# Kernel optimization log

Hardware: AMD Instinct MI355X
Metric: run time of the kernel (lower is better)

Reference implementation:

```python
import math
import jax
import jax.numpy as jnp
from jax import lax

D_MODEL = 1024
BATCH = 2
SEQ = 8192
DEPTH = 4

GRID_W = 64
CTX_LEN = 256
D_MIX = D_MODEL
W_GROUP = D_MIX // 4
EPS = 1e-6
CONV_W = 3
ROPE_BASE = 10000.0

ML_HEADS = 4
ML_DH = W_GROUP // ML_HEADS
ML_CHUNK = 64

MLA_HEADS = 4
MLA_NOPE = 64
MLA_ROPE = 32
MLA_V = W_GROUP // MLA_HEADS
MLA_Q_LORA = 256
MLA_KV_LORA = 128
ATTN_BLOCK = 128

SSD_HEADDIM = 64
SSD_HEADS = W_GROUP // SSD_HEADDIM
SSD_GROUPS = 2
SSD_STATE = 128
SSD_CHUNK = 64

S5_GROUP = 16
S5_NGROUPS = W_GROUP // S5_GROUP
S5_STATE = 64

D_FF = 2816

ML_COLS = 4 * W_GROUP + 4 * ML_HEADS
MLA_COLS = MLA_Q_LORA + MLA_KV_LORA + MLA_ROPE
SSD_COLS = 2 * W_GROUP + 2 * SSD_GROUPS * SSD_STATE + 2 * SSD_HEADS
S5_COLS = W_GROUP
P_IN = ML_COLS + MLA_COLS + SSD_COLS + S5_COLS
SPLIT_IN = (ML_COLS, ML_COLS + MLA_COLS, ML_COLS + MLA_COLS + SSD_COLS)


def rmsnorm(x, g):
    x32 = x.astype(jnp.float32)
    y = x32 * lax.rsqrt(jnp.mean(x32 * x32, axis=-1, keepdims=True) + EPS)
    return (y * g.astype(jnp.float32)).astype(x.dtype)


def modulate(h, shift, scale):
    return h * (1 + scale) + shift


def dwconv(x, w, b=None):
    pad = (CONV_W - 1) // 2
    y = lax.conv_general_dilated(x, w[:, None, :].astype(x.dtype), window_strides=(1,),
                                 padding=((pad, pad),), dimension_numbers=('NWC', 'WIO', 'NWC'),
                                 feature_group_count=x.shape[-1])
    return y if b is None else y + b


def axial_rope_tables(n_tokens, dim):
    rows = n_tokens // GRID_W
    row = jnp.broadcast_to(jnp.arange(rows)[:, None], (rows, GRID_W)).reshape(-1).astype(jnp.float32)
    col = jnp.broadcast_to(jnp.arange(GRID_W)[None, :], (rows, GRID_W)).reshape(-1).astype(jnp.float32)
    n_freq = dim // 4
    inv = ROPE_BASE ** (-jnp.arange(n_freq, dtype=jnp.float32) / n_freq)
    ang = jnp.concatenate([row[:, None] * inv, col[:, None] * inv], axis=-1)
    return jnp.cos(ang), jnp.sin(ang)


def apply_rope(x, cos, sin):
    x1, x2 = jnp.split(x.astype(jnp.float32), 2, axis=-1)
    cs, sn = cos[:, None, :], sin[:, None, :]
    return jnp.concatenate([x1 * cs - x2 * sn, x1 * sn + x2 * cs], axis=-1).astype(x.dtype)


def mlstm_chunked(q, k, v, ig, lf, state):
    bsz, nh, T, dh = q.shape
    nc = T // ML_CHUNK

    def to_chunks(a):
        return jnp.moveaxis(a.reshape(a.shape[:2] + (nc, ML_CHUNK) + a.shape[3:]), 2, 0)

    mask = jnp.tril(jnp.ones((ML_CHUNK, ML_CHUNK), dtype=bool))

    def step(carry, blk):
        C, n, m = carry
        qb, kb, vb, ib, fb = blk
        b = jnp.cumsum(fb, axis=-1)
        dmat = jnp.where(mask, b[..., :, None] - b[..., None, :] + ib[..., None, :], -jnp.inf)
        inter = b + m[..., None]
        m_t = jnp.maximum(inter, jnp.max(dmat, axis=-1))
        w_inter = jnp.exp(inter - m_t)
        s = jnp.einsum('bhtd,bhsd->bhts', qb, kb) * jnp.exp(dmat - m_t[..., None])
        num = jnp.einsum('bhts,bhse->bhte', s, vb) + w_inter[..., None] * jnp.einsum('bhtd,bhde->bhte', qb, C)
        den = jnp.sum(s, axis=-1) + w_inter * jnp.einsum('bhtd,bhd->bht', qb, n)
        h = num / jnp.maximum(jnp.abs(den), jnp.exp(-m_t))[..., None]
        b_last = b[..., -1]
        w_log = b_last[..., None] - b + ib
        m_new = jnp.maximum(b_last + m, jnp.max(w_log, axis=-1))
        decay = jnp.exp(b_last + m - m_new)
        w_s = jnp.exp(w_log - m_new[..., None])
        C = decay[..., None, None] * C + jnp.einsum('bhs,bhsd,bhse->bhde', w_s, kb, vb)
        n = decay[..., None] * n + jnp.einsum('bhs,bhsd->bhd', w_s, kb)
        return (C, n, m_new), h

    state, h = lax.scan(step, state, tuple(to_chunks(a) for a in (q, k, v, ig, lf)))
    return jnp.moveaxis(h, 0, 2).reshape(bsz, nh, T, dh), state


def mlstm_mixer(pc, pl, gate_bias, norm_g):
    def prep(p):
        q, k, v, o, g = jnp.split(p, [W_GROUP, 2 * W_GROUP, 3 * W_GROUP, 4 * W_GROUP], axis=-1)
        bsz, T = p.shape[:2]

        def heads(a):
            return jnp.moveaxis(a.astype(jnp.float32).reshape(bsz, T, ML_HEADS, ML_DH), 2, 1)

        g = jnp.moveaxis(g.astype(jnp.float32).reshape(bsz, T, 4, ML_HEADS) + gate_bias, 1, 3)
        return heads(q), heads(k) * ML_DH ** -0.5, heads(v), o, g

    qc, kc, vc, oc, gc = prep(pc)
    ql, kl, vl, ol, gl = prep(pl)
    bsz = pl.shape[0]
    zero = (jnp.zeros((bsz, ML_HEADS, ML_DH, ML_DH), jnp.float32),
            jnp.zeros((bsz, ML_HEADS, ML_DH), jnp.float32),
            jnp.zeros((bsz, ML_HEADS), jnp.float32))
    flip = lambda a: jnp.flip(a, axis=2)
    hc_sum, hl_sum = 0.0, 0.0
    for d in range(2):
        ctx_args = (qc, kc, vc, gc[:, 2 * d], jax.nn.log_sigmoid(gc[:, 2 * d + 1]))
        lat_args = (ql, kl, vl, gl[:, 2 * d], jax.nn.log_sigmoid(gl[:, 2 * d + 1]))
        if d == 1:
            ctx_args = tuple(flip(a) for a in ctx_args)
            lat_args = tuple(flip(a) for a in lat_args)
        hc, st = mlstm_chunked(*ctx_args, zero)
        hl, _ = mlstm_chunked(*lat_args, st)
        if d == 1:
            hc, hl = flip(hc), flip(hl)
        hc_sum = hc_sum + hc
        hl_sum = hl_sum + hl

    def out(h, o):
        bsz_, _, T, _ = h.shape
        h = rmsnorm(jnp.moveaxis(h, 1, 2), norm_g.reshape(ML_HEADS, ML_DH)).reshape(bsz_, T, W_GROUP)
        return (h * jax.nn.sigmoid(o.astype(jnp.float32))).astype(o.dtype)

    return out(hc_sum, oc), out(hl_sum, ol)


def mla_mixer(pc, pl, q_norm, kv_norm, w_uq, w_ukv, cos, sin):
    scale = (MLA_NOPE + MLA_ROPE) ** -0.5

    def project(p, rotate):
        cq, ckv, kr = jnp.split(p, [MLA_Q_LORA, MLA_Q_LORA + MLA_KV_LORA], axis=-1)
        bsz, T = p.shape[:2]
        q = (rmsnorm(cq, q_norm) @ w_uq).reshape(bsz, T, MLA_HEADS, MLA_NOPE + MLA_ROPE)
        kv = (rmsnorm(ckv, kv_norm) @ w_ukv).reshape(bsz, T, MLA_HEADS, MLA_NOPE + MLA_V)
        q_nope, q_rope = jnp.split(q, [MLA_NOPE], axis=-1)
        k_nope, v = jnp.split(kv, [MLA_NOPE], axis=-1)
        kr = kr[:, :, None, :]
        if rotate:
            q_rope = apply_rope(q_rope, cos, sin)
            kr = apply_rope(kr, cos, sin)
        q = jnp.concatenate([q_nope, q_rope], axis=-1)
        k = jnp.concatenate([k_nope, jnp.broadcast_to(kr, k_nope.shape[:-1] + (MLA_ROPE,))], axis=-1)
        return q, k, v

    def attend(q, k, v):
        s = jnp.einsum('bqhd,bkhd->bhqk', q, k).astype(jnp.float32) * scale
        p = jax.nn.softmax(s, axis=-1).astype(v.dtype)
        return jnp.einsum('bhqk,bkhd->bqhd', p, v)

    qc, kc, vc = project(pc, False)
    ql, kl, vl = project(pl, True)
    bsz, Tc = pc.shape[:2]
    T = pl.shape[1]
    yc = attend(qc, kc, vc).reshape(bsz, Tc, W_GROUP)
    k_all = jnp.concatenate([kl, kc], axis=1)
    v_all = jnp.concatenate([vl, vc], axis=1)
    nb = T // ATTN_BLOCK
    qb = jnp.moveaxis(ql.reshape(bsz, nb, ATTN_BLOCK, MLA_HEADS, MLA_NOPE + MLA_ROPE), 1, 0)
    yl = lax.map(lambda qq: attend(qq, k_all, v_all), qb)
    yl = jnp.moveaxis(yl, 0, 1).reshape(bsz, T, W_GROUP)
    return yc, yl


def ssd_chunked(q, k, v, la, S):
    bsz, nh, T, _ = q.shape
    nc = T // SSD_CHUNK

    def to_chunks(a):
        return jnp.moveaxis(a.reshape(a.shape[:2] + (nc, SSD_CHUNK) + a.shape[3:]), 2, 0)

    mask = jnp.tril(jnp.ones((SSD_CHUNK, SSD_CHUNK), dtype=bool))

    def step(S, blk):
        qb, kb, vb, lb = blk
        cs = jnp.cumsum(lb, axis=-1)
        decay = jnp.exp(jnp.where(mask, cs[..., :, None] - cs[..., None, :], -jnp.inf))
        y = jnp.einsum('bhts,bhsp->bhtp', jnp.einsum('bhtn,bhsn->bhts', qb, kb) * decay, vb) \
            + jnp.exp(cs)[..., None] * jnp.einsum('bhtn,bhnp->bhtp', qb, S)
        w_s = jnp.exp(cs[..., -1:] - cs)
        S = jnp.exp(cs[..., -1])[..., None, None] * S + jnp.einsum('bhs,bhsn,bhsp->bhnp', w_s, kb, vb)
        return S, y

    S, y = lax.scan(step, S, tuple(to_chunks(a) for a in (q, k, v, la)))
    return jnp.moveaxis(y, 0, 2).reshape(bsz, nh, T, v.shape[-1]), S


def ssd_mixer(pc, pl, conv_w, conv_b, a_log, dt_bias, d_skip, norm_g):
    gn = SSD_GROUPS * SSD_STATE
    rep = SSD_HEADS // SSD_GROUPS

    def prep(p):
        z, xbc, dt = jnp.split(p, [W_GROUP, 2 * W_GROUP + 2 * gn], axis=-1)
        xbc = jax.nn.silu(dwconv(xbc, conv_w, conv_b)).astype(jnp.float32)
        xs, bm, cm = jnp.split(xbc, [W_GROUP, W_GROUP + gn], axis=-1)
        bsz, T = p.shape[:2]
        xs = jnp.moveaxis(xs.reshape(bsz, T, SSD_HEADS, SSD_HEADDIM), 2, 1)
        bm = jnp.repeat(jnp.moveaxis(bm.reshape(bsz, T, SSD_GROUPS, SSD_STATE), 2, 1), rep, axis=1)
        cm = jnp.repeat(jnp.moveaxis(cm.reshape(bsz, T, SSD_GROUPS, SSD_STATE), 2, 1), rep, axis=1)
        dt = jax.nn.softplus(dt.astype(jnp.float32).reshape(bsz, T, 2, SSD_HEADS) + dt_bias)
        return z, xs, bm, cm, jnp.moveaxis(dt, 1, 3)

    zc, xc, bc, cc, dtc = prep(pc)
    zl, xl, bl, cl, dtl = prep(pl)
    bsz = pl.shape[0]
    zero = jnp.zeros((bsz, SSD_HEADS, SSD_STATE, SSD_HEADDIM), jnp.float32)
    flip = lambda a: jnp.flip(a, axis=2)
    yc = d_skip[:, None, None] * xc
    yl = d_skip[:, None, None] * xl
    for d in range(2):
        A = -jnp.exp(a_log[d])[:, None]
        ctx_args = (cc, bc * dtc[:, d, ..., None], xc, dtc[:, d] * A)
        lat_args = (cl, bl * dtl[:, d, ..., None], xl, dtl[:, d] * A)
        if d == 1:
            ctx_args = tuple(flip(a) for a in ctx_args)
            lat_args = tuple(flip(a) for a in lat_args)
        hc, S = ssd_chunked(*ctx_args, zero)
        hl, _ = ssd_chunked(*lat_args, S)
        if d == 1:
            hc, hl = flip(hc), flip(hl)
        yc = yc + hc
        yl = yl + hl

    def out(y, z):
        bsz_, _, T, _ = y.shape
        y = jnp.moveaxis(y, 1, 2).reshape(bsz_, T, W_GROUP)
        return rmsnorm(y * jax.nn.silu(z.astype(jnp.float32)), norm_g).astype(z.dtype)

# ... rest of the reference not shown
```

## Files before the change

kernel.hip:

```cpp
#include <hip/hip_runtime.h>
#include <hip/hip_cooperative_groups.h>
#include <cstdio>
#include <cstdint>
namespace cg = cooperative_groups;

#ifndef PROBE_MASK
#define PROBE_MASK 63
#endif
#ifndef ZERO_FILL
#define ZERO_FILL 0
#endif
#ifndef MULTI_LAUNCH
#define MULTI_LAUNCH 0
#endif

typedef unsigned short bf16_t;
typedef short bf16x8 __attribute__((ext_vector_type(8)));
typedef float f32x4 __attribute__((ext_vector_type(4)));
typedef unsigned u32x4 __attribute__((ext_vector_type(4)));
typedef unsigned u32x2 __attribute__((ext_vector_type(2)));
#define DI __device__ __forceinline__
#define MFMA16(a, b, c) __builtin_amdgcn_mfma_f32_16x16x32_bf16((a), (b), (c), 0, 0, 0)

constexpr int NB = 2, T = 8192, TC = 256, NL = 4;
// ... 194 lines not shown
  const int r0 = tid >> 3, cc = tid & 7;
  const bf16_t* ap = A + (size_t)(m0 + r0) * lda + cc * 8;
  const bf16_t* bp = Bt + (size_t)(n0 + r0) * ldb + cc * 8;
  const size_t astep = (size_t)32 * lda, bstep = (size_t)32 * ldb;
  const bf16_t* apx[4];
  if (CLAMP) {
#pragma unroll
    for (int i = 0; i < 4; ++i) { int r = m0 + r0 + 32 * i; r = r < rlo ? rlo : (r > rhi ? rhi : r); apx[i] = A + (size_t)r * lda + cc * 8; }
  }
  if (AMODE == 1) {
#pragma unroll
    for (int i = 0; i < 4; ++i) { const float* q = ssq + (m0 + r0 + 32 * i); rs[i] = rsqrtf((q[0] + q[NROW] + q[2 * NROW] + q[3 * NROW]) * (1.f / 256.f) + 1e-6f); }
  }
  f32x4 acc[4][4];
#pragma unroll
  for (int i = 0; i < 4; ++i)
#pragma unroll
    for (int j = 0; j < 4; ++j) acc[i][j] = (f32x4){0.f, 0.f, 0.f, 0.f};
  const int nk = K >> 6;
#pragma unroll
  for (int i = 0; i < 4; ++i) { ar0[i] = *(const u32x4*)(CLAMP ? apx[i] : ap + i * astep); br0[i] = *(const u32x4*)(bp + i * bstep); }
#pragma unroll
  for (int i = 0; i < 4; ++i) { ar1[i] = *(const u32x4*)((CLAMP ? apx[i] : ap + i * astep) + 64); br1[i] = *(const u32x4*)(bp + i * bstep + 64); }
  for (int kt = 0; kt < nk; kt += 2) {
    GEMM_STEP(ar0, br0, kt)
    GEMM_STEP(ar1, br1, kt + 1)
  }
  if (STAGE == 2) {
    float* Tf = (float*)smem;
#pragma unroll
    for (int h = 0; h < 2; ++h) {
      if (wm == h) {
#pragma unroll
        for (int i = 0; i < 4; ++i)
#pragma unroll
          for (int j = 0; j < 4; ++j) *(f32x4*)(Tf + (16 * i + l15) * 132 + 64 * wn + 16 * j + 4 * g4) = acc[i][j];
      }
      __syncthreads();
#pragma unroll
      for (int q = 0; q < 8; ++q) { const int id = tid + 256 * q, r = id >> 5, c = id & 31; epi(m0 + 64 * h + r, n0 + c * 4, *(const f32x4*)(Tf + r * 132 + c * 4)); }
      __syncthreads();
    }
    return;
  }
#pragma unroll
  for (int i = 0; i < 4; ++i)
#pragma unroll
    for (int j = 0; j < 4; ++j) epi(m0 + 64 * wm + 16 * i + l15, n0 + 64 * wn + 16 * j + 4 * g4, acc[i][j]);
}

DI void store_bf4(bf16_t* dst, f32x4 v) { u32x2 o; o.x = pack2(v[0], v[1]); o.y = pack2(v[2], v[3]); *(u32x2*)dst = o; }

DI void gemm_in_item(const Params& p, int l, int item, char* smem) {
  const int mt = item / 22, nt = item % 22;
  bf16_t* P = (bf16_t*)(p.ws + OFF_P); float* GML = (float*)(p.ws + OFF_GML); float* DTR = (float*)(p.ws + OFF_DTR);
  bf16_t* Ts = (bf16_t*)smem;
  const int m0 = mt * 128, n0 = nt * 128;
  gemm_tile<0, 0>((const bf16_t*)(p.ws + OFF_HY), 1024, (const bf16_t*)(p.ws + OFF_WIN) + (size_t)l * 2816 * 1024, 1024, 1024, mt * 128, nt * 128, smem, nullptr,
               [&](int row, int col, f32x4 v) {
                 store_bf4(Ts + (row - m0) * 136 + (col - n0), v);
                 if (col >= 1024 && col < 1040) *(f32x4*)(GML + (size_t)row * 16 + (col - 1024)) = v;
                 if (col >= 2480 && col < 2488) *(f32x4*)(DTR + (size_t)row * 8 + (col - 2480)) = v;
               });
  __syncthreads();
  { const int tid = ltid();
#pragma unroll
    for (int i = 0; i < 8; ++i) { const int id = tid + 256 * i, r = id >> 4, c = id & 15; *(u32x4*)(P + (size_t)(m0 + r) * PINP + n0 + c * 8) = *(const u32x4*)(Ts + r * 136 + c * 8); } }
  __syncthreads();
}

DI void tile_rstd(const bf16_t* P, int m0, int col0, int ncols, float* rst) {
  const int tid = ltid(), r = tid >> 1, hf = tid & 1, n = ncols >> 1;
  const bf16_t* src = P + (size_t)(m0 + r) * PINP + col0 + hf * n;
  float ss = 0.f;
  for (int c = 0; c < n; c += 8) { const u32x4 q = *(const u32x4*)(src + c);
    ss += bflo(q.x) * bflo(q.x) + bfhi(q.x) * bfhi(q.x) + bflo(q.y) * bflo(q.y) + bfhi(q.y) * bfhi(q.y) + bflo(q.z) * bflo(q.z) + bfhi(q.z) * bfhi(q.z) + bflo(q.w) * bflo(q.w) + bfhi(q.w) * bfhi(q.w); }
  ss += __shfl_xor(ss, 1);
  if (hf == 0) rst[r] = rsqrtf(ss / (float)ncols + 1e-6f);
  __syncthreads();
}
DI void qproj_item(const Params& p, int l, int item, char* smem) {
  const int mt = item / 3, nt = item % 3; const bf16_t* P = (const bf16_t*)(p.ws + OFF_P);
  float* rst = (float*)(smem + 36864);
  tile_rstd(P, mt * 128, C_CQ, 256, rst);
  bf16_t* Q = (bf16_t*)(p.ws + OFF_QRAW);
  gemm_tile<0, 0>(P + C_CQ, PINP, (const bf16_t*)(p.ws + OFF_WUQ) + (size_t)l * 384 * 256, 256, 256, mt * 128, nt * 128, smem, nullptr,
               [&](int row, int col, f32x4 v) { const float r = rst[row - mt * 128]; store_bf4(Q + (size_t)row * 384 + col, v * r); });
  __syncthreads();
}
DI void kvproj_item(const Params& p, int l, int item, char* smem) {
  const int mt = item / 4, nt = item % 4; const bf16_t* P = (const bf16_t*)(p.ws + OFF_P);
  float* rst = (float*)(smem + 36864);
  tile_rstd(P, mt * 128, C_CKV, 128, rst);
  bf16_t* KH = (bf16_t*)(p.ws + OFF_KH); bf16_t* VT = (bf16_t*)(p.ws + OFF_VT);
  gemm_tile<0, 0>(P + C_CKV, PINP, (const bf16_t*)(p.ws + OFF_WUKV) + (size_t)l * 512 * 128, 128, 128, mt * 128, nt * 128, smem, nullptr,
               [&](int row, int col, f32x4 v) {
                 const float r = rst[row - mt * 128]; v = v * r;
                 const int hh = col >> 7, dd = col & 127;
                 int b, tpos; if (row < NLAT) { b = row / T; tpos = row % T; } else { b = (row - NLAT) / TC; tpos = T + (row - NLAT) % TC; }
                 if (dd < 64) store_bf4(KH + ((size_t)(b * 4 + hh) * TALL + tpos) * 64 + dd, v);
                 else {
                   bf16_t* vp = VT + ((size_t)(b * 4 + hh) * 64 + (dd - 64)) * TALL + tpos;
                   vp[0] = f2bf(v[0]); vp[TALL] = f2bf(v[1]); vp[2 * TALL] = f2bf(v[2]); vp[3 * TALL] = f2bf(v[3]);
                 }
               });
  __syncthreads();
}
DI void rope_cs(int t, int i, float& cs, float& sn) {
  const int pos = (i < 8) ? (t >> 6) : (t & 63); const int f = i & 7;
  const float inv = exp2f(-(float)f * (13.287712379549449f / 8.f));
  const float ang = (float)pos * inv;
  cs = cosf(ang); sn = sinf(ang);
}
DI void ropek_item(const Params& p, int item) {
  const int row = item * 256 + ltid();
  const bf16_t* src = (const bf16_t*)(p.ws + OFF_P) + (size_t)row * PINP + C_KR;
  u32x4 q[4];
#pragma unroll
  for (int i = 0; i < 4; ++i) q[i] = *(const u32x4*)(src + i * 8);
  float v[32];
// ... 18 lines not shown
  const int tid = ltid(), lane = tid & 63, w = __builtin_amdgcn_readfirstlane(tid >> 6), l15 = lane & 15, g4 = lane >> 4;
  int b, h, qt, latent;
  if (item < 512) { latent = 1; qt = item & 63; h = (item >> 6) & 3; b = item >> 8; }
  else { latent = 0; const int i2 = item - 512; qt = i2 & 1; h = (i2 >> 1) & 3; b = i2 >> 3; }
  const int qrow0 = latent ? b * T + qt * 128 : NLAT + b * TC + qt * 128;
  bf16_t* Qs = (bf16_t*)smem;
  bf16_t* Ks = (bf16_t*)smem;
  bf16_t* Vs = Ks + 64 * 104;
  const bf16_t* Qraw = (const bf16_t*)(p.ws + OFF_QRAW);
  const float qscale = 0.10206207261596577f * 1.4426950408889634f;
  for (int id = tid; id < 1280; id += 256) {
    const int r = id / 10, cc = id % 10;
    const bf16_t* src = Qraw + (size_t)(qrow0 + r) * 384 + h * 96 + cc * 8;
    const u32x4 q = *(const u32x4*)src;
    float a[8] = {bflo(q.x), bfhi(q.x), bflo(q.y), bfhi(q.y), bflo(q.z), bfhi(q.z), bflo(q.w), bfhi(q.w)};
    if (cc < 8) {
      u32x4 o; o.x = pack2(a[0] * qscale, a[1] * qscale); o.y = pack2(a[2] * qscale, a[3] * qscale); o.z = pack2(a[4] * qscale, a[5] * qscale); o.w = pack2(a[6] * qscale, a[7] * qscale);
      *(u32x4*)(Qs + r * 104 + cc * 8) = o;
    } else {
      const u32x4 q2 = *(const u32x4*)(src + 16);
      float c2[8] = {bflo(q2.x), bfhi(q2.x), bflo(q2.y), bfhi(q2.y), bflo(q2.z), bfhi(q2.z), bflo(q2.w), bfhi(q2.w)};
      float o1[8], o2[8];
#pragma unroll
      for (int j = 0; j < 8; ++j) {
        float cs = 1.f, sn = 0.f;
        if (latent) rope_cs(qt * 128 + r, (cc - 8) * 8 + j, cs, sn);
        o1[j] = (a[j] * cs - c2[j] * sn) * qscale; o2[j] = (a[j] * sn + c2[j] * cs) * qscale;
      }
      u32x4 o; o.x = pack2(o1[0], o1[1]); o.y = pack2(o1[2], o1[3]); o.z = pack2(o1[4], o1[5]); o.w = pack2(o1[6], o1[7]);
      *(u32x4*)(Qs + r * 104 + cc * 8) = o;
      o.x = pack2(o2[0], o2[1]); o.y = pack2(o2[2], o2[3]); o.z = pack2(o2[4], o2[5]); o.w = pack2(o2[6], o2[7]);
      *(u32x4*)(Qs + r * 104 + cc * 8 + 16) = o;
    }
  }
  __syncthreads();
  bf16x8 qf[2][3];
#pragma unroll
  for (int qs = 0; qs < 2; ++qs)
#pragma unroll
    for (int ks = 0; ks < 3; ++ks) qf[qs][ks] = ld_frag(Qs + (32 * w + 16 * qs + l15) * 104 + ks * 32 + g4 * 8);
  __syncthreads();
  const int kt0 = latent ? 0 : 128, kt1 = 132;
  const bf16_t* Kg = (const bf16_t*)(p.ws + OFF_KH) + (size_t)(b * 4 + h) * TALL * 64;
  const bf16_t* Rg = (const bf16_t*)(p.ws + OFF_KR) + (size_t)b * TALL * 32;
  const bf16_t* Vg = (const bf16_t*)(p.ws + OFF_VT) + (size_t)(b * 4 + h) * 64 * TALL;
  u32x4 kr[3], vr[2];
  const int ve0 = tid >> 3, vc = tid & 7;
  {
    kr[0] = *(const u32x4*)(Kg + (size_t)kt0 * 4096 + tid * 8); kr[1] = *(const u32x4*)(Kg + (size_t)kt0 * 4096 + (tid + 256) * 8);
    kr[2] = *(const u32x4*)(Rg + (size_t)kt0 * 2048 + tid * 8);
#pragma unroll
    for (int i = 0; i < 2; ++i) vr[i] = *(const u32x4*)(Vg + (size_t)(ve0 + 32 * i) * TALL + kt0 * 64 + vc * 8);
  }
  float mrun[2] = {-1e30f, -1e30f}, lsum[2] = {0.f, 0.f};
  f32x4 O[4][2];
#pragma unroll
  for (int es = 0; es < 4; ++es)
#pragma unroll
    for (int qs = 0; qs < 2; ++qs) O[es][qs] = (f32x4){0.f, 0.f, 0.f, 0.f};
  constexpr int KVB = 64 * 104 + 64 * 72;
  {
#pragma unroll
    for (int i = 0; i < 2; ++i) { const int id = tid + 256 * i; *(u32x4*)(Ks + (id >> 3) * 104 + (id & 7) * 8) = kr[i]; }
    *(u32x4*)(Ks + (tid >> 2) * 104 + 64 + (tid & 3) * 8) = kr[2];
#pragma unroll
    for (int i = 0; i < 2; ++i) *(u32x4*)(Vs + (ve0 + 32 * i) * 72 + vc * 8) = vr[i];
    if (kt0 + 1 < kt1) {
      kr[0] = *(const u32x4*)(Kg + (size_t)(kt0 + 1) * 4096 + tid * 8); kr[1] = *(const u32x4*)(Kg + (size_t)(kt0 + 1) * 4096 + (tid + 256) * 8);
      kr[2] = *(const u32x4*)(Rg + (size_t)(kt0 + 1) * 2048 + tid * 8);
#pragma unroll
      for (int i = 0; i < 2; ++i) vr[i] = *(const u32x4*)(Vg + (size_t)(ve0 + 32 * i) * TALL + (kt0 + 1) * 64 + vc * 8);
    }
    __syncthreads();
  }
  for (int kt = kt0; kt < kt1; ++kt) {
    const int cur = (kt - kt0) & 1;
    const bf16_t* Kc = Ks + cur * KVB; const bf16_t* Vc = Vs + cur * KVB;
    bf16_t* Kn = Ks + (cur ^ 1) * KVB; bf16_t* Vn = Vs + (cur ^ 1) * KVB;
    if (kt + 1 < kt1) {
#pragma unroll
      for (int i = 0; i < 2; ++i) { const int id = tid + 256 * i; *(u32x4*)(Kn + (id >> 3) * 104 + (id & 7) * 8) = kr[i]; }
      *(u32x4*)(Kn + (tid >> 2) * 104 + 64 + (tid & 3) * 8) = kr[2];
#pragma unroll
      for (int i = 0; i < 2; ++i) *(u32x4*)(Vn + (ve0 + 32 * i) * 72 + vc * 8) = vr[i];
    }
    if (kt + 2 < kt1) {
      kr[0] = *(const u32x4*)(Kg + (size_t)(kt + 2) * 4096 + tid * 8); kr[1] = *(const u32x4*)(Kg + (size_t)(kt + 2) * 4096 + (tid + 256) * 8);
      kr[2] = *(const u32x4*)(Rg + (size_t)(kt + 2) * 2048 + tid * 8);
#pragma unroll
      for (int i = 0; i < 2; ++i) vr[i] = *(const u32x4*)(Vg + (size_t)(ve0 + 32 * i) * TALL + (kt + 2) * 64 + vc * 8);
    }
    __builtin_amdgcn_sched_barrier(0);
    f32x4 sa[4][2];
#pragma unroll
    for (int kb = 0; kb < 4; ++kb)
#pragma unroll
      for (int qs = 0; qs < 2; ++qs) sa[kb][qs] = (f32x4){0.f, 0.f, 0.f, 0.f};
#pragma unroll
    for (int ks = 0; ks < 3; ++ks)
#pragma unroll
      for (int kb = 0; kb < 4; ++kb) {
        const bf16x8 a = ld_frag(Kc + (16 * kb + l15) * 104 + ks * 32 + g4 * 8);
#pragma unroll
        for (int qs = 0; qs < 2; ++qs) sa[kb][qs] = MFMA16(a, qf[qs][ks], sa[kb][qs]);
      }
    bf16x8 pf[2][2];
#pragma unroll
    for (int qs = 0; qs < 2; ++qs) {
      float mx = -1e30f;
#pragma unroll
      for (int kb = 0; kb < 4; ++kb)
#pragma unroll
        for (int j = 0; j < 4; ++j) mx = fmaxf(mx, sa[kb][qs][j]);
      mx = fmaxf(mx, __shfl_xor(mx, 16)); mx = fmaxf(mx, __shfl_xor(mx, 32));
      const float mnew = fmaxf(mrun[qs], mx), alpha = __builtin_amdgcn_exp2f(mrun[qs] - mnew);
      mrun[qs] = mnew;
      float ps = 0.f;
#pragma unroll
      for (int kb = 0; kb < 4; ++kb)
#pragma unroll
        for (int j = 0; j < 4; ++j) { const float e = __builtin_amdgcn_exp2f(sa[kb][qs][j] - mnew); sa[kb][qs][j] = e; ps += e; }
      lsum[qs] = lsum[qs] * alpha + ps;
#pragma unroll
      for (int es = 0; es < 4; ++es) O[es][qs] = O[es][qs] * alpha;
#pragma unroll
      for (int k2 = 0; k2 < 2; ++k2)
        pf[qs][k2] = mk_frag(pack2(sa[2 * k2][qs][0], sa[2 * k2][qs][1]), pack2(sa[2 * k2][qs][2], sa[2 * k2][qs][3]),
                             pack2(sa[2 * k2 + 1][qs][0], sa[2 * k2 + 1][qs][1]), pack2(sa[2 * k2 + 1][qs][2], sa[2 * k2 + 1][qs][3]));
    }
#pragma unroll
    for (int k2 = 0; k2 < 2; ++k2)
#pragma unroll
      for (int es = 0; es < 4; ++es) {
        const bf16_t* vp = Vc + (16 * es + l15) * 72 + 32 * k2 + 4 * g4;
        const u32x2 lo = *(const u32x2*)vp, hi = *(const u32x2*)(vp + 16);
        const bf16x8 a = mk_frag(lo.x, lo.y, hi.x, hi.y);
#pragma unroll
        for (int qs = 0; qs < 2; ++qs) O[es][qs] = MFMA16(a, pf[qs][k2], O[es][qs]);
      }
    __syncthreads();
  }
  bf16_t* Y = (bf16_t*)(p.ws + OFF_HY);
#pragma unroll
  for (int qs = 0; qs < 2; ++qs) {
    float l = lsum[qs]; l += __shfl_xor(l, 16); l += __shfl_xor(l, 32);
    const float inv = 1.f / l;
    const int row = qrow0 + 32 * w + 16 * qs + l15;
#pragma unroll
    for (int es = 0; es < 4; ++es) store_bf4(Y + (size_t)row * 1024 + 256 + h * 64 + 16 * es + 4 * g4, O[es][qs] * inv);
  }
  __syncthreads();
}

DI void chunk_geom(int tcg, int b, int& part, int& tc, int& row0) { part = tcg >= 128; tc = part ? tcg - 128 : tcg; row0 = row_of(b, part, tc * 64); }
DI int chain_slot(int dir, int part, int tc) { return dir ? (part ? 3 - tc : 131 - tc) : (part ? tc : 4 + tc); }

DI void mlstm_p1(const Params& p, int l, int item, char* smem) {
  const int tid = ltid(), lane = tid & 63, w = __builtin_amdgcn_readfirstlane(tid >> 6), l15 = lane & 15, g4 = lane >> 4;
  const int tcg = item % NCH; int r = item / NCH; const int dir = r & 1; r >>= 1; const int h = r & 3, b = r >> 2;
  int part, tc, row0; chunk_geom(tcg, b, part, tc, row0);
  const int c = chain_slot(dir, part, tc), chain = (b * 4 + h) * 2 + dir;
  bf16_t* A = (bf16_t*)smem;
  bf16_t* Bk = A + 80 * 72;
  float* fs = (float*)(Bk + 64 * 72);
  const bf16_t* P = (const bf16_t*)(p.ws + OFF_P); const float* GML = (const float*)(p.ws + OFF_GML);
  float* MLM = (float*)(p.ws + OFF_MLM) + (size_t)(chain * NCH + c) * 32;
  if (tid < 64) {
    const int gi = 2 * dir;
    const float ig = GML[(size_t)(row0 + tid) * 16 + gi * 4 + h] + p.ml_gate_bias[l * 16 + gi * 4 + h];
    const float fg = GML[(size_t)(row0 + tid) * 16 + (gi + 1) * 4 + h] + p.ml_gate_bias[l * 16 + (gi + 1) * 4 + h];
    const float lf = logsigm_f(fg);
    const float pre = wave_incl_scan(lf, lane), tot = __shfl(pre, 63);
    const float bc = dir ? tot - pre + lf : pre;
    const float wlog = tot - bc + ig, mloc = wave_max(wlog), wv = __expf(wlog - mloc);
    fs[tid] = wv; A[64 * 72 + tid] = f2bf(wv);
    if (tid == 0) { MLM[0] = mloc; MLM[1] = tot; }
  }
// ... 113 lines not shown
    }
    __syncthreads();
    f32x4 qc[5];
#pragma unroll
    for (int ns = 0; ns < 5; ++ns) {
      f32x4 a = {0.f, 0.f, 0.f, 0.f};
      const int e = 16 * ns + l15;
#pragma unroll
      for (int ks = 0; ks < 2; ++ks) {
        bf16x8 bfm;
        if (e <= 64) bfm = frag_from_f32(Cst + e * 64 + ks * 32 + g4 * 8, 1.f); else bfm = mk_frag(0u, 0u, 0u, 0u);
        a = MFMA16(ld_frag(Qs + (16 * w + l15) * 72 + ks * 32 + g4 * 8), bfm, a);
      }
      qc[ns] = a;
    }
    f32x4 nm[4];
#pragma unroll
    for (int ns = 0; ns < 4; ++ns) {
      f32x4 a = {0.f, 0.f, 0.f, 0.f};
#pragma unroll
      for (int ks = 0; ks < 2; ++ks) a = MFMA16(ld_frag(Sb + (16 * w + l15) * 72 + ks * 32 + g4 * 8), ld_frag(Vt + (16 * ns + l15) * 72 + ks * 32 + g4 * 8), a);
      nm[ns] = a;
    }
#pragma unroll
    for (int j = 0; j < 4; ++j) {
      const float wi = __expf(bi[j] + m_in - mt[j]);
      const float qn = __shfl(qc[4][j], lane & 48);
      const float den = rsum[j] + wi * qn;
      const float dd = 1.f / fmaxf(fabsf(den), __expf(-mt[j]));
#pragma unroll
      for (int ns = 0; ns < 4; ++ns) hs[ns][j] += (nm[ns][j] + wi * qc[ns][j]) * dd;
    }
  }
  bf16_t* Y = (bf16_t*)(p.ws + OFF_HY);
#pragma unroll
  for (int j = 0; j < 4; ++j) {
    float ss = 0.f;
#pragma unroll
    for (int ns = 0; ns < 4; ++ns) ss += hs[ns][j] * hs[ns][j];
    ss = red16_sum(ss);
    const float rstd = rsqrtf(ss * (1.f / 64.f) + 1e-6f);
    const int row = row0 + 16 * w + 4 * g4 + j;
#pragma unroll
    for (int ns = 0; ns < 4; ++ns) {
      const int ch = h * 64 + 16 * ns + l15;
      const float o = bf2f(P[(size_t)row * PINP + C_MLO + ch]);
      Y[(size_t)row * 1024 + ch] = f2bf(hs[ns][j] * rstd * p.ml_norm[l * 256 + ch] * sigm_f(o));
    }
  }
  __syncthreads();
}

DI void conv_silu8(const Params& p, int l, const bf16_t* P, int row, bool hp, bool hn, int ch, float* out) {
  const bf16_t* src = P + (size_t)row * PINP + C_XBC + ch;
  const u32x4 z = {0u, 0u, 0u, 0u};
  const u32x4 c0 = *(const u32x4*)src, pm = hp ? *(const u32x4*)(src - PINP) : z, nx = hn ? *(const u32x4*)(src + PINP) : z;
  const float* cw = p.ssd_conv_w + (size_t)l * 3 * 768 + ch; const float* cb = p.ssd_conv_b + l * 768 + ch;
  const float a[8] = {bflo(pm.x), bfhi(pm.x), bflo(pm.y), bfhi(pm.y), bflo(pm.z), bfhi(pm.z), bflo(pm.w), bfhi(pm.w)};
  const float m[8] = {bflo(c0.x), bfhi(c0.x), bflo(c0.y), bfhi(c0.y), bflo(c0.z), bfhi(c0.z), bflo(c0.w), bfhi(c0.w)};
  const float n[8] = {bflo(nx.x), bfhi(nx.x), bflo(nx.y), bfhi(nx.y), bflo(nx.z), bfhi(nx.z), bflo(nx.w), bfhi(nx.w)};
#pragma unroll
  for (int j = 0; j < 8; ++j) out[j] = silu_f(cb[j] + cw[j] * a[j] + cw[768 + j] * m[j] + cw[1536 + j] * n[j]);
}
DI void ssd_gates(const Params& p, int l, int dir, int h, int row0, int tid, int lane, float& dt, float& cs, float& tot) {
  const float* DTR = (const float*)(p.ws + OFF_DTR);
  dt = softplus_f(DTR[(size_t)(row0 + tid) * 8 + dir * 4 + h] + p.ssd_dt_bias[l * 8 + dir * 4 + h]);
  const float la = -dt * __expf(p.ssd_a_log[l * 8 + dir * 4 + h]);
  const float pre = wave_incl_scan(la, lane); tot = __shfl(pre, 63);
  cs = dir ? tot - pre + la : pre;
}
DI void ssd_p1(const Params& p, int l, int item, char* smem) {
  const int tid = ltid(), lane = tid & 63, w = __builtin_amdgcn_readfirstlane(tid >> 6), l15 = lane & 15, g4 = lane >> 4;
  const int tcg = item % NCH; int r = item / NCH; const int dir = r & 1; r >>= 1; const int h = r & 3, b = r >> 2;
  int part, tc, row0; chunk_geom(tcg, b, part, tc, row0);
  const int c = chain_slot(dir, part, tc), chain = (b * 4 + h) * 2 + dir, lastc = part ? 3 : 127;
  bf16_t* Xt = (bf16_t*)smem;
  bf16_t* Bt = Xt + 64 * 72;
  float* fs = (float*)(Bt + 128 * 72);
  const bf16_t* P = (const bf16_t*)(p.ws + OFF_P);
  if (tid < 64) {
    float dt, cs, tot; ssd_gates(p, l, dir, h, row0, tid, lane, dt, cs, tot);
    fs[tid] = __expf(tot - cs) * dt;
    if (tid == 0) ((float*)(p.ws + OFF_SSA))[(chain * NCH + c) * 32] = tot;
  }
  __syncthreads();
  const int grp = h >> 1;
  for (int id = tid; id < 64 * 24; id += 256) {
    const int s = id / 24, cc = id % 24;
    const bool hp = !(tc == 0 && s == 0), hn = !(tc == lastc && s == 63);
    float v[8];
    if (cc < 8) { conv_silu8(p, l, P, row0 + s, hp, hn, h * 64 + cc * 8, v); const float wv = fs[s];
#pragma unroll
      for (int j = 0; j < 8; ++j) Xt[(cc * 8 + j) * 72 + s] = f2bf(v[j] * wv); }
    else { const int n0 = (cc - 8) * 8; conv_silu8(p, l, P, row0 + s, hp, hn, 256 + grp * 128 + n0, v);
#pragma unroll
      for (int j = 0; j < 8; ++j) Bt[(n0 + j) * 72 + s] = f2bf(v[j]); }
  }
  __syncthreads();
  float* SS = (float*)(p.ws + OFF_SSDS) + (size_t)(chain * NCH + c) * 8192;
#pragma unroll
  for (int ns = 0; ns < 8; ++ns) {
    f32x4 acc = {0.f, 0.f, 0.f, 0.f};
#pragma unroll
    for (int ks = 0; ks < 2; ++ks) acc = MFMA16(ld_frag(Xt + (16 * w + l15) * 72 + ks * 32 + g4 * 8), ld_frag(Bt + (16 * ns + l15) * 72 + ks * 32 + g4 * 8), acc);
#pragma unroll
    for (int j = 0; j < 4; ++j) SS[(16 * w + 4 * g4 + j) * 128 + 16 * ns + l15] = acc[j];
  }
  __syncthreads();
}
DI void ssd_p2(const Params& p, int item) {
  const int gi = item * 256 + ltid(), chain = gi >> 13, e = gi & 8191;
  float* SS = (float*)(p.ws + OFF_SSDS) + (size_t)chain * NCH * 8192 + e;
  const float* SA = (const float*)(p.ws + OFF_SSA) + (size_t)chain * NCH * 32;
  float S = 0.f;
  for (int c0 = 0; c0 < NCH; c0 += 12) {
// ... 242 lines not shown
        const u32x4 uu = *(const u32x4*)(Ts + lr * 136 + c8), gm = *(const u32x4*)(Ts + (lr - 1) * 136 + 64 + c8), g0 = *(const u32x4*)(Ts + lr * 136 + 64 + c8), gn = *(const u32x4*)(Ts + (lr + 1) * 136 + 64 + c8);
        const float uf[8] = {bflo(uu.x), bfhi(uu.x), bflo(uu.y), bfhi(uu.y), bflo(uu.z), bfhi(uu.z), bflo(uu.w), bfhi(uu.w)};
        const float a[8] = {bflo(gm.x), bfhi(gm.x), bflo(gm.y), bfhi(gm.y), bflo(gm.z), bfhi(gm.z), bflo(gm.w), bfhi(gm.w)};
        const float m[8] = {bflo(g0.x), bfhi(g0.x), bflo(g0.y), bfhi(g0.y), bflo(g0.z), bfhi(g0.z), bflo(g0.w), bfhi(g0.w)};
        const float n[8] = {bflo(gn.x), bfhi(gn.x), bflo(gn.y), bfhi(gn.y), bflo(gn.z), bfhi(gn.z), bflo(gn.w), bfhi(gn.w)};
        float o[8];
#pragma unroll
        for (int j = 0; j < 8; ++j) o[j] = silu_f(cw[c8 + j] * a[j] + cw[DFF + c8 + j] * m[j] + cw[2 * DFF + c8 + j] * n[j]) * uf[j];
        u32x4 ov; ov.x = pack2(o[0], o[1]); ov.y = pack2(o[2], o[3]); ov.z = pack2(o[4], o[5]); ov.w = pack2(o[6], o[7]);
        *(u32x4*)(ACT + (size_t)(seq0 + t) * DFF + nt * 64 + c8) = ov;
      }
    }
  }
  __syncthreads();
}
DI void ffndown_item(const Params& p, int l, int item, char* smem) {
  const int mt = item >> 3, nt = item & 7;
  const float* MOD = (const float*)(p.ws + OFF_MOD);
  gemm_tile<0, 2>((const bf16_t*)(p.ws + OFF_R), DFF, (const bf16_t*)(p.ws + OFF_WDN) + (size_t)l * 1024 * 2816, 2816, 2816, mt * 128, nt * 128, smem, nullptr,
               [&](int row, int col, f32x4 v) {
                 const int s = row < NLAT ? row / T : 2;
                 const f32x4 gt = *(const f32x4*)(MOD + (size_t)(l * 3 + s) * 6144 + 5120 + col);
                 float* xp = row < NLAT ? p.xb + (size_t)row * 1024 + col : (float*)(p.ws + OFF_CTX) + (size_t)(row - NLAT) * 1024 + col;
                 *(f32x4*)xp = *(f32x4*)xp + gt * v;
               });
}
DI void final_item(const Params& p, int item) {
  const int lane = ltid() & 63, w = __builtin_amdgcn_readfirstlane(ltid() >> 6), row = item * 4 + w;
  float* x = p.xb + (size_t)row * 1024;
  float4 v[4]; float ss = 0.f;
#pragma unroll
  for (int i = 0; i < 4; ++i) { v[i] = *(const float4*)(x + (i * 64 + lane) * 4); ss += v[i].x * v[i].x + v[i].y * v[i].y + v[i].z * v[i].z + v[i].w * v[i].w; }
  ss = wave_sum(ss);
  const float rstd = rsqrtf(ss * (1.f / 1024.f) + 1e-6f);
#pragma unroll
  for (int i = 0; i < 4; ++i) {
    const int k = (i * 64 + lane) * 4; const float4 g = *(const float4*)(p.final_norm + k);
    float4 o; o.x = v[i].x * rstd * g.x; o.y = v[i].y * rstd * g.y; o.z = v[i].z * rstd * g.z; o.w = v[i].w * rstd * g.w;
    *(float4*)(x + k) = o;
  }
}

constexpr int PPL = 10;
constexpr int N_PHASES = 2 + NL * PPL;
#define FOR_ITEMS(n) for (int it = blockIdx.x; it < (n); it += gridDim.x)

DI void run_phase(const Params& p, int ph, char* smem) {
  if (ph == 0) { FOR_ITEMS(P0_ITEMS) p0_item(p, it, smem); return; }
  if (ph == N_PHASES - 1) { FOR_ITEMS(NLAT / 4) final_item(p, it); return; }
  const int l = (ph - 1) / PPL, k = (ph - 1) % PPL;
  const int mtiles = (l == NL - 1) ? 128 : 132;
  switch (k) {
    case 0: FOR_ITEMS(NROW / 4) norm_item(p, l, 0, it); break;
    case 1: FOR_ITEMS(132 * 22) gemm_in_item(p, l, it, smem); break;
    case 2: FOR_ITEMS(2112) s5_p1(p, l, it, smem); break;
    case 3: {
      constexpr int n0 = 2112, n1 = n0 + 2112, n2 = n1 + 528, n3 = n2 + 396, n5 = n3 + 66;
      FOR_ITEMS(n5 + 16) {
        if (it < n0) ssd_p1(p, l, it, smem);
        else if (it < n1) mlstm_p1(p, l, it - n0, smem);
        else if (it < n2) kvproj_item(p, l, it - n1, smem);
        else if (it < n3) qproj_item(p, l, it - n2, smem);
        else if (it < n5) ropek_item(p, it - n3);
        else s5_p2(p, l, it - n5);
      }
    } break;
    case 4: {
      constexpr int n0 = 528, n1 = n0 + 512, n2 = n1 + 260;
      FOR_ITEMS(n2) { if (it < n0) s5_p3(p, l, it, smem); else if (it < n1) ssd_p2(p, it - n0); else mlstm_p2(p, it - n1); }
    } break;
    case 5: {
      constexpr int n0 = 528, n2 = n0 + 1056, n3x = n2 + 1056, n3 = n3x + 264;
      const bool late = blockIdx.x >= (gridDim.x >> 1);
      if (!late) { FOR_ITEMS(n0) attn_item(p, it, smem); }
      FOR_ITEMS(n3) {
        if (it < n0) continue;
        if (it < n2) ssd_p3(p, l, it - n0, smem);
        else if (it < n3x) mlstm_p3(p, l, it - n2, smem);
        else glu_item(p, l, it - n3x, smem);
      }
      if (late) { FOR_ITEMS(n0) attn_item(p, it, smem); }
    } break;
    case 6: FOR_ITEMS(mtiles * 8) outproj_item(p, l, it, smem); break;
    case 7: FOR_ITEMS(mtiles * 32) norm_item(p, l, 1, it); break;
    case 8: FOR_ITEMS(((l == NL - 1) ? 132 : 138) * 44) ffnup_item(p, l, it, smem); break;
    case 9: FOR_ITEMS(mtiles * 8) ffndown_item(p, l, it, smem); break;
  }
}

#ifndef HASH_LO
#define HASH_LO OFF_MOD
#define HASH_HI WS_NEED
#endif
#ifndef PROBE_N
#define PROBE_N 0
#endif
DI void hash_dump(const Params& p) {
  const size_t NOUT = (size_t)NLAT * 1024, nw = (HASH_HI - HASH_LO) / 4;
  const unsigned* wsw = (const unsigned*)(p.ws + HASH_LO);
  for (size_t i = (size_t)blockIdx.x * 256 + threadIdx.x; i < NOUT; i += (size_t)gridDim.x * 256) {
    unsigned h = 12345u;
    for (size_t j = i; j < nw; j += NOUT) h = h * 1664525u + wsw[j];
    p.xb[i] = (float)(h & 0xFFFFFFu);
  }
}

#define XB_TMO      128
// ... 107 lines not shown
```

Baseline: 6.780 ms.

## Fuse SSD depthwise conv+SiLU into input GEMM epilogue with halo tiles; lazy softmax rescale

```diff
diff --git a/kernel.hip b/kernel.hip
--- a/kernel.hip
+++ b/kernel.hip
@@ -270,20 +270,47 @@
 DI void store_bf4(bf16_t* dst, f32x4 v) { u32x2 o; o.x = pack2(v[0], v[1]); o.y = pack2(v[2], v[3]); *(u32x2*)dst = o; }
 
 DI void gemm_in_item(const Params& p, int l, int item, char* smem) {
-  const int mt = item / 22, nt = item % 22;
+  const int mtile = item / 22, nt = item % 22;
+  int seq0, slen, ti;
+  if (mtile < 132) { seq0 = (mtile / 66) * T; slen = T; ti = mtile % 66; }
+  else { const int j = mtile - 132; seq0 = NLAT + (j / 3) * TC; slen = TC; ti = j % 3; }
+  const int m0 = seq0 + 126 * ti - 1, n0 = nt * 128;
   bf16_t* P = (bf16_t*)(p.ws + OFF_P); float* GML = (float*)(p.ws + OFF_GML); float* DTR = (float*)(p.ws + OFF_DTR);
   bf16_t* Ts = (bf16_t*)smem;
-  const int m0 = mt * 128, n0 = nt * 128;
-  gemm_tile<0, 0>((const bf16_t*)(p.ws + OFF_HY), 1024, (const bf16_t*)(p.ws + OFF_WIN) + (size_t)l * 2816 * 1024, 1024, 1024, mt * 128, nt * 128, smem, nullptr,
-               [&](int row, int col, f32x4 v) {
-                 store_bf4(Ts + (row - m0) * 136 + (col - n0), v);
-                 if (col >= 1024 && col < 1040) *(f32x4*)(GML + (size_t)row * 16 + (col - 1024)) = v;
-                 if (col >= 2480 && col < 2488) *(f32x4*)(DTR + (size_t)row * 8 + (col - 2480)) = v;
-               });
-  __syncthreads();
-  { const int tid = ltid();
-#pragma unroll
-    for (int i = 0; i < 8; ++i) { const int id = tid + 256 * i, r = id >> 4, c = id & 15; *(u32x4*)(P + (size_t)(m0 + r) * PINP + n0 + c * 8) = *(const u32x4*)(Ts + r * 136 + c * 8); } }
+  auto epi = [&](int row, int col, f32x4 v) {
+    const int lr = row - m0, t = 126 * ti - 1 + lr;
+    store_bf4(Ts + lr * 136 + (col - n0), v);
+    if (lr >= 1 && lr <= 126 && t < slen) {
+      if (col >= 1024 && col < 1040) *(f32x4*)(GML + (size_t)row * 16 + (col - 1024)) = v;
+      if (col >= 2480 && col < 2488) *(f32x4*)(DTR + (size_t)row * 8 + (col - 2480)) = v;
+    }
+  };
+  gemm_tile<0, 0, decltype(epi), 1>((const bf16_t*)(p.ws + OFF_HY), 1024, (const bf16_t*)(p.ws + OFF_WIN) + (size_t)l * 2816 * 1024, 1024, 1024, m0, n0, smem, nullptr, epi, seq0, seq0 + slen - 1);
+  __syncthreads();
+  {
+    const int tid = ltid();
+    const float* cw = p.ssd_conv_w + (size_t)l * 3 * 768; const float* cb = p.ssd_conv_b + l * 768;
+#pragma unroll
+    for (int q = 0; q < 8; ++q) {
+      const int id = tid + 256 * q, lr = 1 + (id >> 4), c8 = (id & 15) * 8, t = 126 * ti - 1 + lr, col = n0 + c8;
+      if (id < 2016 && t < slen) {
+        u32x4 o = *(const u32x4*)(Ts + lr * 136 + c8);
+        if (col >= C_XBC && col < C_XBC + 768) {
+          const int ch = col - C_XBC;
+          const u32x4 z = {0u, 0u, 0u, 0u};
+          const u32x4 pm = t > 0 ? *(const u32x4*)(Ts + (lr - 1) * 136 + c8) : z, nx = t + 1 < slen ? *(const u32x4*)(Ts + (lr + 1) * 136 + c8) : z;
+          const float a[8] = {bflo(pm.x), bfhi(pm.x), bflo(pm.y), bfhi(pm.y), bflo(pm.z), bfhi(pm.z), bflo(pm.w), bfhi(pm.w)};
+          const float m[8] = {bflo(o.x), bfhi(o.x), bflo(o.y), bfhi(o.y), bflo(o.z), bfhi(o.z), bflo(o.w), bfhi(o.w)};
+          const float n[8] = {bflo(nx.x), bfhi(nx.x), bflo(nx.y), bfhi(nx.y), bflo(nx.z), bfhi(nx.z), bflo(nx.w), bfhi(nx.w)};
+          float r[8];
+#pragma unroll
+          for (int j = 0; j < 8; ++j) r[j] = silu_f(cb[ch + j] + cw[ch + j] * a[j] + cw[768 + ch + j] * m[j] + cw[1536 + ch + j] * n[j]);
+          o.x = pack2(r[0], r[1]); o.y = pack2(r[2], r[3]); o.z = pack2(r[4], r[5]); o.w = pack2(r[6], r[7]);
+        }
+        *(u32x4*)(P + (size_t)(seq0 + t) * PINP + col) = o;
+      }
+    }
+  }
   __syncthreads();
 }
 
@@ -408,7 +435,7 @@
 #pragma unroll
     for (int i = 0; i < 2; ++i) vr[i] = *(const u32x4*)(Vg + (size_t)(ve0 + 32 * i) * TALL + kt0 * 64 + vc * 8);
   }
-  float mrun[2] = {-1e30f, -1e30f}, lsum[2] = {0.f, 0.f};
+  float mrun[2] = {0.f, 0.f}, lsum[2] = {0.f, 0.f};
   f32x4 O[4][2];
 #pragma unroll
   for (int es = 0; es < 4; ++es)
@@ -451,7 +478,7 @@
 #pragma unroll
     for (int kb = 0; kb < 4; ++kb)
 #pragma unroll
-      for (int qs = 0; qs < 2; ++qs) sa[kb][qs] = (f32x4){0.f, 0.f, 0.f, 0.f};
+      for (int qs = 0; qs < 2; ++qs) { const float nm = -mrun[qs]; sa[kb][qs] = (f32x4){nm, nm, nm, nm}; }
 #pragma unroll
     for (int ks = 0; ks < 3; ++ks)
 #pragma unroll
@@ -461,6 +488,7 @@
         for (int qs = 0; qs < 2; ++qs) sa[kb][qs] = MFMA16(a, qf[qs][ks], sa[kb][qs]);
       }
     bf16x8 pf[2][2];
+    float dl[2];
 #pragma unroll
     for (int qs = 0; qs < 2; ++qs) {
       float mx = -1e30f;
@@ -469,16 +497,29 @@
 #pragma unroll
         for (int j = 0; j < 4; ++j) mx = fmaxf(mx, sa[kb][qs][j]);
       mx = fmaxf(mx, __shfl_xor(mx, 16)); mx = fmaxf(mx, __shfl_xor(mx, 32));
-      const float mnew = fmaxf(mrun[qs], mx), alpha = __builtin_amdgcn_exp2f(mrun[qs] - mnew);
-      mrun[qs] = mnew;
+      dl[qs] = (kt == kt0) ? mx : fmaxf(mx, 0.f);
+    }
+    const bool grew = (kt == kt0) || __builtin_amdgcn_ballot_w64(dl[0] > 0.f || dl[1] > 0.f) != 0ull;
+#pragma unroll
+    for (int qs = 0; qs < 2; ++qs) {
       float ps = 0.f;
-#pragma unroll
-      for (int kb = 0; kb < 4; ++kb)
-#pragma unroll
-        for (int j = 0; j < 4; ++j) { const float e = __builtin_amdgcn_exp2f(sa[kb][qs][j] - mnew); sa[kb][qs][j] = e; ps += e; }
-      lsum[qs] = lsum[qs] * alpha + ps;
-#pragma unroll
-      for (int es = 0; es < 4; ++es) O[es][qs] = O[es][qs] * alpha;
+      if (grew) {
+        const float d = dl[qs], alpha = (kt == kt0) ? 0.f : __builtin_amdgcn_exp2f(-d);
+        mrun[qs] += d;
+#pragma unroll
+        for (int kb = 0; kb < 4; ++kb)
+#pragma unroll
+          for (int j = 0; j < 4; ++j) { const float e = __builtin_amdgcn_exp2f(sa[kb][qs][j] - d); sa[kb][qs][j] = e; ps += e; }
+        lsum[qs] = lsum[qs] * alpha + ps;
+#pragma unroll
+        for (int es = 0; es < 4; ++es) O[es][qs] = O[es][qs] * alpha;
+      } else {
+#pragma unroll
+        for (int kb = 0; kb < 4; ++kb)
+#pragma unroll
+          for (int j = 0; j < 4; ++j) { const float e = __builtin_amdgcn_exp2f(sa[kb][qs][j]); sa[kb][qs][j] = e; ps += e; }
+        lsum[qs] += ps;
+      }
 #pragma unroll
       for (int k2 = 0; k2 < 2; ++k2)
         pf[qs][k2] = mk_frag(pack2(sa[2 * k2][qs][0], sa[2 * k2][qs][1]), pack2(sa[2 * k2][qs][2], sa[2 * k2][qs][3]),
@@ -698,15 +739,8 @@
 }
 
 DI void conv_silu8(const Params& p, int l, const bf16_t* P, int row, bool hp, bool hn, int ch, float* out) {
-  const bf16_t* src = P + (size_t)row * PINP + C_XBC + ch;
-  const u32x4 z = {0u, 0u, 0u, 0u};
-  const u32x4 c0 = *(const u32x4*)src, pm = hp ? *(const u32x4*)(src - PINP) : z, nx = hn ? *(const u32x4*)(src + PINP) : z;
-  const float* cw = p.ssd_conv_w + (size_t)l * 3 * 768 + ch; const float* cb = p.ssd_conv_b + l * 768 + ch;
-  const float a[8] = {bflo(pm.x), bfhi(pm.x), bflo(pm.y), bfhi(pm.y), bflo(pm.z), bfhi(pm.z), bflo(pm.w), bfhi(pm.w)};
-  const float m[8] = {bflo(c0.x), bfhi(c0.x), bflo(c0.y), bfhi(c0.y), bflo(c0.z), bfhi(c0.z), bflo(c0.w), bfhi(c0.w)};
-  const float n[8] = {bflo(nx.x), bfhi(nx.x), bflo(nx.y), bfhi(nx.y), bflo(nx.z), bfhi(nx.z), bflo(nx.w), bfhi(nx.w)};
-#pragma unroll
-  for (int j = 0; j < 8; ++j) out[j] = silu_f(cb[j] + cw[j] * a[j] + cw[768 + j] * m[j] + cw[1536 + j] * n[j]);
+  const u32x4 c0 = *(const u32x4*)(P + (size_t)row * PINP + C_XBC + ch);
+  out[0] = bflo(c0.x); out[1] = bfhi(c0.x); out[2] = bflo(c0.y); out[3] = bfhi(c0.y); out[4] = bflo(c0.z); out[5] = bfhi(c0.z); out[6] = bflo(c0.w); out[7] = bfhi(c0.w);
 }
 DI void ssd_gates(const Params& p, int l, int dir, int h, int row0, int tid, int lane, float& dt, float& cs, float& tot) {
   const float* DTR = (const float*)(p.ws + OFF_DTR);
@@ -1055,7 +1089,7 @@
   const int mtiles = (l == NL - 1) ? 128 : 132;
   switch (k) {
     case 0: FOR_ITEMS(NROW / 4) norm_item(p, l, 0, it); break;
-    case 1: FOR_ITEMS(132 * 22) gemm_in_item(p, l, it, smem); break;
+    case 1: FOR_ITEMS(138 * 22) gemm_in_item(p, l, it, smem); break;
     case 2: FOR_ITEMS(2112) s5_p1(p, l, it, smem); break;
     case 3: {
       constexpr int n0 = 2112, n1 = n0 + 2112, n2 = n1 + 528, n3 = n2 + 396, n5 = n3 + 66;
```

Result: faster. 6.565 ms (-3.2%).
